# Kernel tuning notes

Measured on AMD Instinct MI355X. Metric: run time of the kernel, lower is better.

The kernel has to match this reference:

```python
"""Two-layer hybrid decoder trunk: interleaved and parallel token mixers, macaron SwiGLU, memory cross-attention.

Inputs:  x (BATCH, SEQ, D_MODEL) float32, mem (BATCH, 256, D_MODEL) float32, and per-layer parameters
         stacked on a leading layer axis (even-layer / odd-layer mixer parameters on their own axes).
Output:  (BATCH, SEQ, D_MODEL) float32.

Layer l (all mixing causal):
  x += 1/2 * SwiGLU_1(RMSNorm(x))
  even l: x += W_out [ sliding-window GQA + sinks + ALiBi heads | stick-breaking heads ](RMSNorm(x) @ W_in)
  odd  l: x += W_out DilatedMixture_{(128,1),(512,4),(2048,16)}(RMSNorm(x) @ W_in)
  x += CrossAttn(RMSNorm(x), RMSNorm(mem))      (4 heads into 256 memory tokens)
  x += 1/2 * SwiGLU_2(RMSNorm(x))
"""
import jax, jax.numpy as jnp
from jax import lax
import numpy as np

D_MODEL = 1024
BATCH = 4
SEQ = 4096
DEPTH = 2

HEAD_DIM = 64
BLOCK = 128
A_Q_HEADS = 8
A_KV_HEADS = 2
A_GROUP = A_Q_HEADS // A_KV_HEADS
A_WINDOW = 128
B_HEADS = 8
C_HEADS = 16
C_PATTERNS = ((128, 1), (512, 4), (2048, 16))
MEM_LEN = 256
X_HEADS = 4
X_HEAD_DIM = D_MODEL // X_HEADS
D_FF = 2816
RMS_EPS = 1e-6

A_Q_W = A_Q_HEADS * HEAD_DIM
A_KV_W = A_KV_HEADS * HEAD_DIM
B_W = B_HEADS * HEAD_DIM
EVEN_IN = A_Q_W + 2 * A_KV_W + 3 * B_W
EVEN_MIX = A_Q_W + B_W
ODD_IN = 3 * C_HEADS * HEAD_DIM
ODD_MIX = C_HEADS * HEAD_DIM


def rms_norm(x, g):
    xf = x.astype(jnp.float32)
    y = xf * lax.rsqrt(jnp.mean(xf * xf, axis=-1, keepdims=True) + RMS_EPS)
    return (y * g.astype(jnp.float32)).astype(x.dtype)


def alibi_slopes(n_heads):
    return jnp.asarray(2.0 ** (-8.0 * np.arange(1, n_heads + 1) / n_heads), dtype=jnp.float32)


def swiglu_ffn(x, w_gu, w_down):
    gate, up = jnp.split(x @ w_gu, 2, axis=-1)
    return (jax.nn.silu(gate) * up) @ w_down


def banded_attention(q, k, v, slopes, max_dist, step, sinks=None):
    b, l, hkv, g, dh = q.shape
    nb = -(-l // BLOCK)
    lp = nb * BLOCK
    pad = lp - l
    qb = jnp.pad(q, ((0, 0), (0, pad), (0, 0), (0, 0), (0, 0))).reshape(b, nb, BLOCK, hkv, g, dh)
    kv_pad = ((0, 0), (BLOCK, pad), (0, 0), (0, 0))
    k = jnp.pad(k, kv_pad).reshape(b, nb + 1, BLOCK, hkv, dh)
    v = jnp.pad(v, kv_pad).reshape(b, nb + 1, BLOCK, hkv, dh)
    kb = jnp.concatenate([k[:, :-1], k[:, 1:]], axis=2)
    vb = jnp.concatenate([v[:, :-1], v[:, 1:]], axis=2)
    s = jnp.einsum('bnqhgd,bnkhd->bnhgqk', qb, kb).astype(jnp.float32) * (dh ** -0.5)
    dist = jnp.arange(BLOCK)[:, None] + BLOCK - jnp.arange(2 * BLOCK)[None, :]
    kpos = jnp.arange(nb)[:, None] * BLOCK - BLOCK + jnp.arange(2 * BLOCK)[None, :]
    valid = (dist >= 0) & (dist <= max_dist) & (kpos[:, None, :] >= 0)
    bias = -(slopes.astype(jnp.float32) * step)[:, :, None, None] * dist.astype(jnp.float32)
    s = jnp.where(valid[None, :, None, None], s + bias[None, None], -jnp.inf)
    m = jnp.max(s, axis=-1)
    if sinks is not None:
        sk = sinks.astype(jnp.float32)[..., None]
        m = jnp.maximum(m, sk)
    p = jnp.exp(s - m[..., None])
    denom = jnp.sum(p, axis=-1)
    if sinks is not None:
        denom = denom + jnp.exp(sk - m)
    o = jnp.einsum('bnhgqk,bnkhd->bnqhgd', (p / denom[..., None]).astype(v.dtype), vb)
    lse = m + jnp.log(denom)
    o = o.reshape(b, lp, hkv, g, dh)[:, :l]
    lse = jnp.moveaxis(lse, -1, 2).reshape(b, lp, hkv, g)[:, :l]
    return o, lse


def stick_breaking_attention(q, k, v):
    b, s, h, dh = q.shape
    nb = s // BLOCK
    qb = q.reshape(b, nb, BLOCK, h, dh).transpose(1, 0, 2, 3, 4)
    spos = jnp.arange(s)
    scale = dh ** -0.5

    def one_block(args):
        i, qi = args
        z = jnp.einsum('bqhd,bkhd->bhqk', qi, k).astype(jnp.float32) * scale
        tpos = i * BLOCK + jnp.arange(BLOCK)
        strict = spos[None, :] < tpos[:, None]
        log_keep = jnp.where(strict, jax.nn.log_sigmoid(-z), 0.0)
        log_after = lax.cumsum(log_keep, axis=3, reverse=True) - log_keep
        a = jnp.where(strict, jnp.exp(jax.nn.log_sigmoid(z) + log_after), 0.0)
        return jnp.einsum('bhqk,bkhd->bqhd', a.astype(v.dtype), v)

    o = lax.map(one_block, (jnp.arange(nb), qb))
    return o.transpose(1, 0, 2, 3, 4).reshape(b, s, h, dh)


def dilated_attention(q, k, v, slopes):
    b, s, h, dh = q.shape
    outs, lses = [], []
    for window, dil in C_PATTERNS:
        sp = -(-s // dil) * dil
        ls = sp // dil

        def strided(t):
            t = jnp.pad(t, ((0, 0), (0, sp - s), (0, 0), (0, 0)))
            return t.reshape(b, ls, dil, h, dh).transpose(0, 2, 1, 3, 4).reshape(b * dil, ls, h, dh)

        o, lse = banded_attention(strided(q)[:, :, :, None], strided(k), strided(v),
                                  slopes[:, None], window // dil, dil)
        o = o[:, :, :, 0].reshape(b, dil, ls, h, dh).transpose(0, 2, 1, 3, 4).reshape(b, sp, h, dh)[:, :s]
        lse = lse[..., 0].reshape(b, dil, ls, h).transpose(0, 2, 1, 3).reshape(b, sp, h)[:, :s]
        outs.append(o)
        lses.append(lse)
    w = jax.nn.softmax(jnp.stack(lses), axis=0)
    o = jnp.sum(w[..., None] * jnp.stack(outs).astype(jnp.float32), axis=0)
    return o.astype(q.dtype)


def even_mixer(h, w_in, q_gain, k_gain, sinks, w_out):
    b, s, _ = h.shape
    cuts = np.cumsum([A_Q_W, A_KV_W, A_KV_W, B_W, B_W]).tolist()
    qa, ka, va, qb, kb, vb = jnp.split(h @ w_in, cuts, axis=-1)
    qa = rms_norm(qa.reshape(b, s, A_KV_HEADS, A_GROUP, HEAD_DIM), q_gain)
    ka = rms_norm(ka.reshape(b, s, A_KV_HEADS, HEAD_DIM), k_gain)
    va = va.reshape(b, s, A_KV_HEADS, HEAD_DIM)
    slopes_a = alibi_slopes(A_Q_HEADS).reshape(A_KV_HEADS, A_GROUP)
    o_a, _ = banded_attention(qa, ka, va, slopes_a, A_WINDOW - 1, 1,
                              sinks.reshape(A_KV_HEADS, A_GROUP))
    o_b = stick_breaking_attention(qb.reshape(b, s, B_HEADS, HEAD_DIM),
                                   kb.reshape(b, s, B_HEADS, HEAD_DIM),
                                   vb.reshape(b, s, B_HEADS, HEAD_DIM))
    o = jnp.concatenate([o_a.reshape(b, s, A_Q_W), o_b.reshape(b, s, B_W)], axis=-1)
    return o @ w_out


def odd_mixer(h, w_in, q_gain, k_gain, w_out):
    b, s, _ = h.shape
    qkv = (h @ w_in).reshape(b, s, 3, C_HEADS, HEAD_DIM)
    q = rms_norm(qkv[:, :, 0], q_gain)
    k = rms_norm(qkv[:, :, 1], k_gain)
    o = dilated_attention(q, k, qkv[:, :, 2], alibi_slopes(C_HEADS))
    return o.reshape(b, s, ODD_MIX) @ w_out


def memory_cross_attention(h, m, w_q, w_kv, q_gain, k_gain, w_o):
    b, s, _ = h.shape
    q = rms_norm((h @ w_q).reshape(b, s, X_HEADS, X_HEAD_DIM), q_gain)
    kv = (m @ w_kv).reshape(b, m.shape[1], 2, X_HEADS, X_HEAD_DIM)
    k = rms_norm(kv[:, :, 0], k_gain)
    v = kv[:, :, 1]
    sc = jnp.einsum('bqhd,bkhd->bhqk', q, k).astype(jnp.float32) * (X_HEAD_DIM ** -0.5)
    p = jax.nn.softmax(sc, axis=-1).astype(v.dtype)
    o = jnp.einsum('bhqk,bkhd->bqhd', p, v).reshape(b, s, X_HEADS * X_HEAD_DIM)
    return o @ w_o


def setup_inputs(seed: int = 0) -> dict:
    key = jax.random.key(seed)
    k = jax.random.split(key, 25)
    n_even = (DEPTH + 1) // 2
    n_odd = DEPTH // 2
    f32 = jnp.float32

    def dense(kk, shape, fan_in):
        return jax.random.normal(kk, shape, f32) * (fan_in ** -0.5)

    def gain(kk, shape):
        return 1.0 + 0.02 * jax.random.normal(kk, shape, f32)

    return {
        'x': jax.random.normal(k[0], (BATCH, SEQ, D_MODEL), f32),
        'mem': jax.random.normal(k[1], (BATCH, MEM_LEN, D_MODEL), f32),
        'ffn1_norm': gain(k[2], (DEPTH, D_MODEL)),
        'ffn1_w_gu': dense(k[3], (DEPTH, D_MODEL, 2 * D_FF), D_MODEL),
        'ffn1_w_down': dense(k[4], (DEPTH, D_FF, D_MODEL), D_FF),
        'mix_norm': gain(k[5], (DEPTH, D_MODEL)),
        'ev_w_in': dense(k[6], (n_even, D_MODEL, EVEN_IN), D_MODEL),
        'ev_q_gain': gain(k[7], (n_even, HEAD_DIM)),
        'ev_k_gain': gain(k[8], (n_even, HEAD_DIM)),
        'ev_sinks': 0.5 * jax.random.normal(k[9], (n_even, A_Q_HEADS), f32),
        'ev_w_out': dense(k[10], (n_even, EVEN_MIX, D_MODEL), EVEN_MIX),
        'od_w_in': dense(k[11], (n_odd, D_MODEL, ODD_IN), D_MODEL),
        'od_q_gain': gain(k[12], (n_odd, HEAD_DIM)),
        'od_k_gain': gain(k[13], (n_odd, HEAD_DIM)),
        'od_w_out': dense(k[14], (n_odd, ODD_MIX, D_MODEL), ODD_MIX),
        'xa_norm': gain(k[15], (DEPTH, D_MODEL)),
        'xa_mem_norm': gain(k[16], (DEPTH, D_MODEL)),
        'xa_w_q': dense(k[17], (DEPTH, D_MODEL, X_HEADS * X_HEAD_DIM), D_MODEL),
        'xa_w_kv': dense(k[18], (DEPTH, D_MODEL, 2 * X_HEADS * X_HEAD_DIM), D_MODEL),
        'xa_q_gain': gain(k[19], (DEPTH, X_HEAD_DIM)),
        'xa_k_gain': gain(k[20], (DEPTH, X_HEAD_DIM)),
        'xa_w_o': dense(k[21], (DEPTH, X_HEADS * X_HEAD_DIM, D_MODEL), X_HEADS * X_HEAD_DIM),
        'ffn2_norm': gain(k[22], (DEPTH, D_MODEL)),
        'ffn2_w_gu': dense(k[23], (DEPTH, D_MODEL, 2 * D_FF), D_MODEL),
        'ffn2_w_down': dense(k[24], (DEPTH, D_FF, D_MODEL), D_FF),
    }


def reference(x, mem, ffn1_norm, ffn1_w_gu, ffn1_w_down, mix_norm,
              ev_w_in, ev_q_gain, ev_k_gain, ev_sinks, ev_w_out,
              od_w_in, od_q_gain, od_k_gain, od_w_out,
              xa_norm, xa_mem_norm, xa_w_q, xa_w_kv, xa_q_gain, xa_k_gain, xa_w_o,
              ffn2_norm, ffn2_w_gu, ffn2_w_down):
    for layer in range(DEPTH):
        x = x + 0.5 * swiglu_ffn(rms_norm(x, ffn1_norm[layer]), ffn1_w_gu[layer], ffn1_w_down[layer])
        h = rms_norm(x, mix_norm[layer])
        if layer % 2 == 0:
            j = layer // 2
            x = x + even_mixer(h, ev_w_in[j], ev_q_gain[j], ev_k_gain[j], ev_sinks[j], ev_w_out[j])
        else:
            j = layer // 2
            x = x + odd_mixer(h, od_w_in[j], od_q_gain[j], od_k_gain[j], od_w_out[j])
        x = x + memory_cross_attention(rms_norm(x, xa_norm[layer]), rms_norm(mem, xa_mem_norm[layer]),
                                       xa_w_q[layer], xa_w_kv[layer], xa_q_gain[layer],
                                       xa_k_gain[layer], xa_w_o[layer])
        x = x + 0.5 * swiglu_ffn(rms_norm(x, ffn2_norm[layer]), ffn2_w_gu[layer], ffn2_w_down[layer])
    return x
```

## Files before the change

kernel.hip:

```cpp
#include <hip/hip_runtime.h>
#include <hip/hip_cooperative_groups.h>
#include <cstdio>
#include <cstdint>
namespace cg = cooperative_groups;

#define DI __device__ __forceinline__
typedef unsigned short bf16_t;
typedef short bf16x8 __attribute__((ext_vector_type(8)));
typedef short s16x4 __attribute__((ext_vector_type(4)));
typedef float f32x16 __attribute__((ext_vector_type(16)));
typedef __bf16 bf2_t __attribute__((ext_vector_type(2)));
typedef float f2_t __attribute__((ext_vector_type(2)));
typedef short v4i16_t __attribute__((ext_vector_type(4)));
#define MFMA(a, b, c) __builtin_amdgcn_mfma_f32_32x32x16_bf16((a), (b), (c), 0, 0, 0)

constexpr int T = 16384, S = 4096, D = 1024, DFF = 2816, NGU = 5632;
constexpr float EPS = 1e-6f;
constexpr float LOG2E = 1.4426950408889634f;
constexpr float LN2 = 0.6931471805599453f;

constexpr size_t SZ_GU = (size_t)NGU * D * 2, SZ_DN = (size_t)D * DFF * 2, SZ_MM = (size_t)D * D * 2;
constexpr size_t OFF_GU1 = 0;
constexpr size_t OFF_DN1 = OFF_GU1 + 2 * SZ_GU;
constexpr size_t OFF_GU2 = OFF_DN1 + 2 * SZ_DN;
constexpr size_t OFF_DN2 = OFF_GU2 + 2 * SZ_GU;
constexpr size_t OFF_WQ = OFF_DN2 + 2 * SZ_DN;
constexpr size_t OFF_WKV = OFF_WQ + 2 * SZ_MM;
constexpr size_t OFF_WO = OFF_WKV + 4 * SZ_MM;
constexpr size_t OFF_EVIN = OFF_WO + 2 * SZ_MM;
constexpr size_t OFF_EVOUT = OFF_EVIN + (size_t)2304 * D * 2;
constexpr size_t OFF_ODIN = OFF_EVOUT + SZ_MM;
constexpr size_t OFF_ODOUT = OFF_ODIN + (size_t)3072 * D * 2;
constexpr size_t OFF_XB = OFF_ODOUT + SZ_MM;
constexpr size_t OFF_BIG = OFF_XB + (size_t)T * D * 2;
constexpr size_t OFF_MEMB = OFF_BIG + (size_t)T * 3072 * 2;
constexpr size_t OFF_KN = OFF_MEMB + SZ_MM;
constexpr size_t OFF_VT = OFF_KN + 2 * SZ_MM;
constexpr size_t OFF_SSQ = OFF_VT + 2 * SZ_MM;
constexpr size_t OFF_SSQM = OFF_SSQ + (size_t)9 * T * 4;
constexpr size_t OFF_KMAX = OFF_SSQM + 4096;
constexpr size_t OFF_BAR = OFF_KMAX + 256;
constexpr size_t OFF_KF = OFF_BAR + 256;
constexpr size_t WS_NEED = OFF_KF + 2 * SZ_MM;

#ifndef PROBE_MASK
#define PROBE_MASK 0
#endif
#ifndef PROBE_GEMM
#define PROBE_GEMM 0
#endif
constexpr int NTHR = 512;
constexpr int NST = 4;
constexpr int STAGE_B = 32768;
constexpr int OPB = 16384;
constexpr int LDS_BYTES = 131072;

struct Params { const float* in[25]; float* out; char* ws; };

DI unsigned pk2(float a, float b) { f2_t v = {a, b}; bf2_t r = __builtin_convertvector(v, bf2_t); return __builtin_bit_cast(unsigned, r); }
DI float bflo(unsigned w) { return __uint_as_float(w << 16); }
DI float bfhi(unsigned w) { return __uint_as_float(w & 0xffff0000u); }
DI int otid() { int t = threadIdx.x; asm volatile("" : "+v"(t)); return t; }
DI int crow(int i, int h) { return (i & 3) + 8 * (i >> 2) + 4 * h; }
DI float fexp2(float x) { return __builtin_amdgcn_exp2f(x); }
DI float flog2(float x) { return __builtin_amdgcn_logf(x); }

struct WJob { const float* src; bf16_t* dst; const float* gain; int K, N, gu; };

DI int wjob_tiles(int j) {
    if (j < 14) {
        const int kind = j >> 1;
        switch (kind) {
            case 0: case 2: return 16 * 88;
            case 1: case 3: return 44 * 16;
            case 4: return 256;
            case 5: return 512;
            default: return 256;
        }
    }
    if (j == 14) return 16 * 36;
    if (j == 16) return 16 * 48;
    return 256;
}

DI WJob get_wjob(const Params& P, int j) {
    WJob w; w.gain = nullptr; w.gu = 0;
    bf16_t* wsb = (bf16_t*)P.ws;
    if (j < 14) {
        const int kind = j >> 1, l = j & 1;
        switch (kind) {
            case 0: w.src = P.in[3] + (size_t)l * D * NGU; w.dst = (bf16_t*)(P.ws + OFF_GU1 + l * SZ_GU); w.gain = P.in[2] + l * D; w.K = D; w.N = NGU; w.gu = 1; break;
            case 1: w.src = P.in[4] + (size_t)l * DFF * D; w.dst = (bf16_t*)(P.ws + OFF_DN1 + l * SZ_DN); w.K = DFF; w.N = D; w.gu = 2; break;
            case 2: w.src = P.in[23] + (size_t)l * D * NGU; w.dst = (bf16_t*)(P.ws + OFF_GU2 + l * SZ_GU); w.gain = P.in[22] + l * D; w.K = D; w.N = NGU; w.gu = 1; break;
            case 3: w.src = P.in[24] + (size_t)l * DFF * D; w.dst = (bf16_t*)(P.ws + OFF_DN2 + l * SZ_DN); w.K = DFF; w.N = D; w.gu = 2; break;
            case 4: w.src = P.in[17] + (size_t)l * D * D; w.dst = (bf16_t*)(P.ws + OFF_WQ + l * SZ_MM); w.gain = P.in[15] + l * D; w.K = D; w.N = D; w.gu = 2; break;
            case 5: w.src = P.in[18] + (size_t)l * D * 2048; w.dst = (bf16_t*)(P.ws + OFF_WKV + l * 2 * SZ_MM); w.gain = P.in[16] + l * D; w.K = D; w.N = 2048; break;
            default: w.src = P.in[21] + (size_t)l * D * D; w.dst = (bf16_t*)(P.ws + OFF_WO + l * SZ_MM); w.K = D; w.N = D; w.gu = 2; break;
        }
    } else if (j == 14) { w.src = P.in[6]; w.dst = (bf16_t*)(P.ws + OFF_EVIN); w.gain = P.in[5]; w.K = D; w.N = 2304; w.gu = 3; }
    else if (j == 15) { w.src = P.in[10]; w.dst = (bf16_t*)(P.ws + OFF_EVOUT); w.K = D; w.N = D; w.gu = 2; }
    else if (j == 16) { w.src = P.in[11]; w.dst = (bf16_t*)(P.ws + OFF_ODIN); w.gain = P.in[5] + D; w.K = D; w.N = 3072; w.gu = 2; }
    else { w.src = P.in[14]; w.dst = (bf16_t*)(P.ws + OFF_ODOUT); w.K = D; w.N = D; w.gu = 2; }
    (void)wsb;
    return w;
}

DI void wconv_tile(const WJob& w, int t, float* sm, int tid, bool act) {
    const int ntn = w.N >> 6; const int tk = t / ntn, tn = t - tk * ntn;
    if (act) {
#pragma unroll
        for (int p = 0; p < 4; ++p) {
            const int kr = p * 16 + (tid >> 4);
            typedef float f32x4nt __attribute__((ext_vector_type(4)));
            const f32x4nt v = __builtin_nontemporal_load((const f32x4nt*)(w.src + (size_t)(tk * 64 + kr) * w.N + tn * 64 + (tid & 15) * 4));
            const float g = w.gain ? w.gain[tk * 64 + kr] : 1.f;
            float* sp = sm + kr * 65 + (tid & 15) * 4;
            sp[0] = v[0] * g; sp[1] = v[1] * g; sp[2] = v[2] * g; sp[3] = v[3] * g;
        }
    }
    __syncthreads();
    if (act) {
        const int n = tid >> 2, kq = tid & 3; const int ng = tn * 64 + n;
        int drow = ng;
        if (w.gu == 1) drow = ng < DFF ? ((ng >> 7) * 256 + (ng & 127)) : (((ng - DFF) >> 7) * 256 + 128 + ((ng - DFF) & 127));
        else if (w.gu >= 2) {
            int a = ng;
            if (w.gu == 3) a = ng < 512 ? ng : ng < 768 ? ng + 512 : ng < 1280 ? ng - 256 : ng;
            drow = (a & ~255) + (((a >> 5) & 1) << 7) + (((a >> 6) & 3) << 5) + (a & 31);
        }
        unsigned o[8];
#pragma unroll
        for (int e = 0; e < 8; ++e) o[e] = pk2(sm[(kq * 16 + 2 * e) * 65 + n], sm[(kq * 16 + 2 * e + 1) * 65 + n]);
        uint4* dp = (uint4*)(w.dst + (size_t)drow * w.K + tk * 64 + kq * 16);
        dp[0] = make_uint4(o[0], o[1], o[2], o[3]); dp[1] = make_uint4(o[4], o[5], o[6], o[7]);
    }
    __syncthreads();
}

DI float wave_sum(float v) {
    v += __shfl_xor(v, 1); v += __shfl_xor(v, 2); v += __shfl_xor(v, 4); v += __shfl_xor(v, 8); v += __shfl_xor(v, 16); v += __shfl_xor(v, 32);
    return v;
}

DI void rowconv(const float* src, bf16_t* dst, float* ssq, int row, int lane) {
    const float* xr = src + (size_t)row * D;
    float ss = 0.f;
#pragma unroll
    for (int p = 0; p < 4; ++p) {
        const float4 v = *(const float4*)(xr + p * 256 + lane * 4);
        ss += v.x * v.x + v.y * v.y + v.z * v.z + v.w * v.w;
        *(uint2*)(dst + (size_t)row * D + p * 256 + lane * 4) = make_uint2(pk2(v.x, v.y), pk2(v.z, v.w));
    }
    ss = wave_sum(ss);
    if (lane == 0) ssq[row] = ss;
}

DI void phase0(const Params& P, char* smem) {
    const int tid = otid(), lane = tid & 63, wid = tid >> 6;
    float* ssq = (float*)(P.ws + OFF_SSQ);
    for (int i = blockIdx.x * NTHR + tid; i < 8 * T; i += gridDim.x * NTHR) ssq[T + i] = 0.f;
    if (blockIdx.x == 0 && tid < 32) ((unsigned*)(P.ws + OFF_KMAX))[tid] = 0u;
    constexpr int NW = 12352 / 2, NX = T / 8, NM = 1024 / 8;
    for (int u = blockIdx.x; u < NW + NX + NM; u += gridDim.x) {
        if (u < NW) {
            const int half = tid >> 8;
            int t = 2 * u + half, j = 0;
            for (; j < 17; ++j) { const int c = wjob_tiles(j); if (t < c) break; t -= c; }
            const WJob w = get_wjob(P, j);
            wconv_tile(w, t, (float*)smem + half * (64 * 65), tid & 255, true);
        } else if (u < NW + NX) {
            rowconv(P.in[0], (bf16_t*)(P.ws + OFF_XB), ssq, (u - NW) * 8 + wid, lane);
        } else {
            rowconv(P.in[1], (bf16_t*)(P.ws + OFF_MEMB), (float*)(P.ws + OFF_SSQM), (u - NW - NX) * 8 + wid, lane);
        }
    }
}

struct GJob {
    const bf16_t* A; const bf16_t* W;
    int lda, ksplit, kextra, K, ntm, ntn, mode;
    const float* rs;
    bf16_t* O; int ldo;
    const float* xin; float* xout; bf16_t* xb; float* ssq_out; float alpha;
    const float* qg; const float* kg; int qn_end, kn_end;
    bf16_t* vt;
};

typedef __attribute__((address_space(3))) unsigned* ldsu_t;
typedef const __attribute__((address_space(1))) unsigned* glbu_t;
DI void glds16(const bf16_t* g, char* l) { __builtin_amdgcn_global_load_lds((glbu_t)(const void*)g, (ldsu_t)(void*)l, 16, 0, 0); }

DI void gemm_tile(const GJob& J, int t, char* smem, bool dry) {
    const int tid = otid(), lane = tid & 63, wid = tid >> 6, wr = wid >> 2, wc = wid & 3;
    const int r = lane & 31, h = lane >> 5;
    int tm, tn;
    { const int gsz = 32 * J.ntn; const int g = t / gsz; const int rem = t - g * gsz; const int rows = min(32, J.ntm - g * 32); tn = rem / rows; tm = g * 32 + (rem - tn * rows); }
    const int lrow = wid * 16 + (lane >> 2);
    const int csw = ((lane & 3) ^ ((lane >> 4) & 3)) * 8;
    const bf16_t* Ag = J.A + (size_t)(tm * 256 + lrow) * J.lda + csw;
    const bf16_t* Wg = J.W + (size_t)(tn * 256 + lrow) * J.K + csw;
    const size_t astr = (size_t)128 * J.lda, wstr = (size_t)128 * J.K;
    char* lb = smem + tid * 16;
    const int nk = J.K >> 5;
#define GLDS(kt, buf) do { const int k0_ = (kt) * 32; const int ka_ = k0_ + (k0_ >= J.ksplit ? J.kextra : 0); char* l_ = lb + (buf) * STAGE_B; \
        glds16(Ag + ka_, l_); glds16(Ag + astr + ka_, l_ + 8192); glds16(Wg + k0_, l_ + OPB); glds16(Wg + wstr + k0_, l_ + OPB + 8192); } while (0)
    f32x16 acc[4][2];
#pragma unroll
    for (int a = 0; a < 4; ++a)
// ... 266 lines not shown
                    }
                }
        }
    }
};

template <class Epi, class Sched, bool ALIGN_EPI = false, bool SP2 = false>
__device__ __forceinline__ void gemm_phase(PG8_LAS unsigned char* lds, const Gemm g, const Sched& S, const Epi& E) {
    const int tid = otid(), wid = __builtin_amdgcn_readfirstlane(tid >> 6), lane = tid & 63, wr = wid >> 2, wc = wid & 3, fr = lane & 15, fq = lane >> 4;
    const int K = g.K, nt = K / BK;
    unsigned voffA[2], voffB[2];
#pragma unroll
    for (int i = 0; i < 2; ++i) { int R, C; stage_rc(tid * 16 + i * 8192, R, C); const int Rb = Epi::PERM ? ((R & ~31) + perm32(R & 31)) : R;
        voffA[i] = (unsigned)(R * g.lda + C) * 2u; voffB[i] = (unsigned)(Rb * K + C) * 2u; }
    const size_t kstep = (size_t)(BK * 2);
    const size_t hstepA = (size_t)HALF * g.lda * 2, hstepB = (size_t)HALF * K * 2;
    const size_t tstepA = 2 * hstepA, tstepB = 2 * hstepB;
    const unsigned ldsw = (unsigned)wid * 1024u;
    const int aoff = lds_byte(wr * 64 + fr, fq * 8), boff = lds_byte(wc * 32 + fr, fq * 8);
#define PG8_SA(b, h) (((b) * 2 + (h)) * HTB)
#define PG8_SB(b, h) ((4 + (b) * 2 + (h)) * HTB)
#define PG8_STAGE(bufoff, gbase, voff) do { _Pragma("unroll") for (int _i = 0; _i < 2; ++_i) \
        __builtin_amdgcn_global_load_lds((const unsigned*)((const char*)(gbase) + (voff)[_i]), (PG8_LAS unsigned*)(lds + (bufoff) + ldsw + _i * 8192), 16, 0, 0); } while (0)
#define PG8_LDA(dst, b, h) do { _Pragma("unroll") for (int m = 0; m < 4; ++m) _Pragma("unroll") for (int k = 0; k < 2; ++k) dst[m][k] = *(const PG8_LAS bf16x8*)(lds + PG8_SA(b, h) + aoff + m * 2048 + k * 1024); } while (0)
#define PG8_LDB(dst, b, h) do { _Pragma("unroll") for (int n = 0; n < 2; ++n) _Pragma("unroll") for (int k = 0; k < 2; ++k) dst[n][k] = *(const PG8_LAS bf16x8*)(lds + PG8_SB(b, h) + boff + n * 2048 + k * 1024); } while (0)
#define PG8_MMA(ai, bj, At, Bt) do { __builtin_amdgcn_s_setprio(1); _Pragma("unroll") for (int m = 0; m < 4; ++m) _Pragma("unroll") for (int n = 0; n < 2; ++n) _Pragma("unroll") for (int k = 0; k < 2; ++k) \
        acc[ai][bj][m][n] = __builtin_amdgcn_mfma_f32_16x16x32_bf16(Bt[n][k], At[m][k], acc[ai][bj][m][n], 0, 0, 0); __builtin_amdgcn_s_setprio(0); } while (0)
#define PG8_WAIT_V(n) asm volatile("s_waitcnt vmcnt(" #n ")" ::: "memory")
#define PG8_WAIT_L(n) asm volatile("s_waitcnt lgkmcnt(" #n ")" ::: "memory")
#define PG8_BAR __builtin_amdgcn_s_barrier()
#define PG8_SCHED __builtin_amdgcn_sched_barrier(0)
    Unit cur, nxt; int ui = 0;
    if (!S.next(0, cur)) return;
    f32x4 acc[2][2][4][2];
#pragma unroll
    for (int a = 0; a < 2; ++a)
#pragma unroll
        for (int b = 0; b < 2; ++b)
#pragma unroll
            for (int m = 0; m < 4; ++m)
#pragma unroll
                for (int n = 0; n < 2; ++n) acc[a][b][m][n] = (f32x4){0.f, 0.f, 0.f, 0.f};
    bf16x8 At[4][2], B0[2][2], B1[2][2];
    const char* cA = (const char*)g.A + (size_t)cur.pm * tstepA; const char* cB = (const char*)g.Bt + (size_t)cur.pn * tstepB;
    S.a_ready(cur);
    if constexpr (SP2) {
        PG8_STAGE(PG8_SB(0, 0), cB, voffB); PG8_STAGE(PG8_SB(0, 1), cB + hstepB, voffB); PG8_STAGE(PG8_SA(0, 0), cA, voffA); PG8_STAGE(PG8_SA(0, 1), cA + hstepA, voffA);
        if (wr == 1) PG8_BAR;
        PG8_WAIT_V(2); PG8_BAR;
        PG8_STAGE(PG8_SB(1, 0), cB + kstep, voffB); PG8_STAGE(PG8_SA(1, 0), cA + kstep, voffA); PG8_STAGE(PG8_SB(1, 1), cB + hstepB + kstep, voffB);
        PG8_WAIT_V(6); PG8_BAR;
    } else {
        PG8_STAGE(PG8_SB(0, 0), cB, voffB); PG8_STAGE(PG8_SA(0, 0), cA, voffA); PG8_STAGE(PG8_SB(0, 1), cB + hstepB, voffB); PG8_STAGE(PG8_SA(0, 1), cA + hstepA, voffA);
        if (wr == 1) PG8_BAR;
        PG8_WAIT_V(4); PG8_BAR;
        PG8_STAGE(PG8_SB(1, 0), cB + kstep, voffB); PG8_STAGE(PG8_SA(1, 0), cA + kstep, voffA); PG8_STAGE(PG8_SB(1, 1), cB + hstepB + kstep, voffB);
        PG8_WAIT_V(6); PG8_BAR;
    }
    for (;;) {
        const bool has_next = S.next(ui + 1, nxt);
        const char* nA = has_next ? (const char*)g.A + (size_t)nxt.pm * tstepA : cA; const char* nB = has_next ? (const char*)g.Bt + (size_t)nxt.pn * tstepB : cB;
        for (int t = 0; t < nt; t += 2) {
            const bool last = (t == nt - 2);
            const char* a1 = cA + (size_t)(t + 1) * kstep;
            const char* a2 = last ? nA : cA + (size_t)(t + 2) * kstep; const char* b2 = last ? nB : cB + (size_t)(t + 2) * kstep;
            const char* a3 = a2 + kstep; const char* b3 = b2 + kstep;
            if (last && has_next) S.a_ready(nxt);
            if constexpr (SP2) {
            PG8_LDB(B0, 0, 0); PG8_LDB(B1, 0, 1); PG8_SCHED; PG8_LDA(At, 0, 0); PG8_STAGE(PG8_SA(1, 1), a1 + hstepA, voffA);
            PG8_WAIT_V(8); PG8_WAIT_L(0); PG8_BAR; PG8_MMA(0, 0, At, B0); PG8_MMA(0, 1, At, B1); PG8_BAR; PG8_SCHED;
            PG8_LDA(At, 0, 1); PG8_STAGE(PG8_SB(0, 0), b2, voffB); PG8_STAGE(PG8_SB(0, 1), b2 + hstepB, voffB); PG8_STAGE(PG8_SA(0, 0), a2, voffA);
            PG8_WAIT_V(8); PG8_WAIT_L(0); PG8_BAR; PG8_MMA(1, 0, At, B0); PG8_MMA(1, 1, At, B1); PG8_BAR; PG8_SCHED;
            PG8_LDB(B0, 1, 0); PG8_LDB(B1, 1, 1); PG8_SCHED; PG8_LDA(At, 1, 0); PG8_STAGE(PG8_SA(0, 1), a2 + hstepA, voffA);
            PG8_WAIT_V(8); PG8_WAIT_L(0); PG8_BAR; PG8_MMA(0, 0, At, B0); PG8_MMA(0, 1, At, B1); PG8_BAR; PG8_SCHED;
            PG8_LDA(At, 1, 1); PG8_STAGE(PG8_SB(1, 0), b3, voffB); PG8_STAGE(PG8_SB(1, 1), b3 + hstepB, voffB); PG8_STAGE(PG8_SA(1, 0), a3, voffA);
            PG8_WAIT_V(8); PG8_WAIT_L(0); PG8_BAR; PG8_MMA(1, 0, At, B0); PG8_MMA(1, 1, At, B1); PG8_BAR; PG8_SCHED;
            } else {
            PG8_LDB(B0, 0, 0); PG8_SCHED; PG8_LDA(At, 0, 0); PG8_STAGE(PG8_SA(1, 1), a1 + hstepA, voffA);
            PG8_WAIT_L(8); PG8_BAR; PG8_WAIT_L(0); PG8_MMA(0, 0, At, B0); PG8_BAR; PG8_SCHED;
            PG8_LDB(B1, 0, 1); PG8_STAGE(PG8_SB(0, 0), b2, voffB);
            PG8_BAR; PG8_WAIT_L(0); PG8_MMA(0, 1, At, B1); PG8_BAR;
            PG8_LDA(At, 0, 1); PG8_STAGE(PG8_SA(0, 0), a2, voffA);
            PG8_BAR; PG8_WAIT_L(0); PG8_MMA(1, 0, At, B0); PG8_BAR; PG8_SCHED;
            PG8_STAGE(PG8_SB(0, 1), b2 + hstepB, voffB);
            PG8_WAIT_V(6); PG8_BAR; PG8_MMA(1, 1, At, B1); PG8_BAR;
            PG8_LDB(B0, 1, 0); PG8_SCHED; PG8_LDA(At, 1, 0); PG8_STAGE(PG8_SA(0, 1), a2 + hstepA, voffA);
            PG8_WAIT_L(8); PG8_BAR; PG8_WAIT_L(0); PG8_MMA(0, 0, At, B0); PG8_BAR; PG8_SCHED;
            PG8_LDB(B1, 1, 1); PG8_STAGE(PG8_SB(1, 0), b3, voffB);
            PG8_BAR; PG8_WAIT_L(0); PG8_MMA(0, 1, At, B1); PG8_BAR;
            PG8_LDA(At, 1, 1); PG8_STAGE(PG8_SA(1, 0), a3, voffA);
            PG8_BAR; PG8_WAIT_L(0); PG8_MMA(1, 0, At, B0); PG8_BAR; PG8_SCHED;
            PG8_STAGE(PG8_SB(1, 1), b3 + hstepB, voffB);
            PG8_WAIT_V(6); PG8_BAR; PG8_MMA(1, 1, At, B1); PG8_BAR;
            }
        }
        if constexpr (ALIGN_EPI) { if (wr == 0) PG8_BAR; }
        if constexpr (!Epi::AFTER_DRAIN) { E(acc, cur, wr, wc, fr, fq); S.done(cur); }
        if (!has_next) break;
#pragma unroll
        for (int a = 0; a < 2; ++a)
#pragma unroll
            for (int b = 0; b < 2; ++b)
#pragma unroll
                for (int m = 0; m < 4; ++m)
#pragma unroll
                    for (int n = 0; n < 2; ++n) acc[a][b][m][n] = (f32x4){0.f, 0.f, 0.f, 0.f};
        cur = nxt; cA = nA; cB = nB; ++ui;
        if constexpr (ALIGN_EPI) { if (wr == 1) PG8_BAR; }
    }
    PG8_WAIT_V(0);
    if constexpr (!ALIGN_EPI) { if (wr == 0) PG8_BAR; }
    PG8_BAR;
    if constexpr (Epi::AFTER_DRAIN) { E.fused(acc, cur, wr, wc, fr, fq, lds, wid, lane); S.done(cur); }
#undef PG8_SA
#undef PG8_SB
#undef PG8_STAGE
#undef PG8_LDA
#undef PG8_LDB
#undef PG8_MMA
#undef PG8_WAIT_V
#undef PG8_WAIT_L
#undef PG8_BAR
#undef PG8_SCHED
}
}

#define KV_DECL uint4 rk0, rk1, rk2, rk3, rv0, rv1, rv2, rv3
#define KV_LOAD(kb_, dil_) do { const int kk_ = lane >> 3; \
    const bf16_t* p0_ = qkv + (rowb + min(max((kb_) + (dil_) * kk_, 0), S - 1)) * ld + (lane & 7) * 8; \
    const bf16_t* p1_ = qkv + (rowb + min(max((kb_) + (dil_) * (kk_ + 8), 0), S - 1)) * ld + (lane & 7) * 8; \
    const bf16_t* p2_ = qkv + (rowb + min(max((kb_) + (dil_) * (kk_ + 16), 0), S - 1)) * ld + (lane & 7) * 8; \
    const bf16_t* p3_ = qkv + (rowb + min(max((kb_) + (dil_) * (kk_ + 24), 0), S - 1)) * ld + (lane & 7) * 8; \
    rk0 = *(const uint4*)(p0_ + kcol); rk1 = *(const uint4*)(p1_ + kcol); rk2 = *(const uint4*)(p2_ + kcol); rk3 = *(const uint4*)(p3_ + kcol); \
    rv0 = *(const uint4*)(p0_ + vcol); rv1 = *(const uint4*)(p1_ + vcol); rv2 = *(const uint4*)(p2_ + vcol); rv3 = *(const uint4*)(p3_ + vcol); } while (0)
#define KV_STORE() do { char* wp_ = vl + (lane >> 3) * 144 + (lane & 7) * 16; \
    *(uint4*)(wp_) = rk0; *(uint4*)(wp_ + 8 * 144) = rk1; *(uint4*)(wp_ + 16 * 144) = rk2; *(uint4*)(wp_ + 24 * 144) = rk3; \
    *(uint4*)(wp_ + 4608) = rv0; *(uint4*)(wp_ + 4608 + 8 * 144) = rv1; *(uint4*)(wp_ + 4608 + 16 * 144) = rv2; *(uint4*)(wp_ + 4608 + 24 * 144) = rv3; } while (0)

DI bf16x8 v_frag(const char* vbase, int s, int dt) {
    typedef __attribute__((address_space(3))) v4i16_t* lp_t;
    const char* a = vbase + s * (16 * 144) + dt * 64;
    const s16x4 lo = __builtin_bit_cast(s16x4, __builtin_amdgcn_ds_read_tr16_b64_v4i16((lp_t)(a)));
    const s16x4 hi = __builtin_bit_cast(s16x4, __builtin_amdgcn_ds_read_tr16_b64_v4i16((lp_t)(a + 8 * 144)));
    return __builtin_shufflevector(lo, hi, 0, 1, 2, 3, 4, 5, 6, 7);
}

template <int OFF> DI bf16x8 pack8v(const f32x16& p) {
    typedef unsigned u32x4 __attribute__((ext_vector_type(4)));
    u32x4 w; w[0] = pk2(p[OFF + 0], p[OFF + 1]); w[1] = pk2(p[OFF + 2], p[OFF + 3]); w[2] = pk2(p[OFF + 4], p[OFF + 5]); w[3] = pk2(p[OFF + 6], p[OFF + 7]);
    return __builtin_bit_cast(bf16x8, w);
}

DI void win_attn_wave(bf16_t* qkv, int ld, int b, int qcol, int kcol, int vcol, int tq0, int qstride,
                      float slope2, float m_init, float l_init, int mode, char* vl, int lane, bool dry) {
    const int r = lane & 31, h = lane >> 5;
    const size_t rowb = (size_t)b * S;
    const int tq = tq0 + qstride * r;
    const int tqlast = tq0 + qstride * 31;
    bf16x8 qf[4];
    {
        const bf16_t* qp = qkv + (rowb + tq) * ld + qcol + h * 32;
#pragma unroll
        for (int ks = 0; ks < 4; ++ks) qf[ks] = *(const bf16x8*)(qp + ks * 8);
    }
    f32x16 o0, o1;
#pragma unroll
    for (int i = 0; i < 16; ++i) { o0[i] = 0.f; o1[i] = 0.f; }
    float m = m_init, l = (h == 0) ? l_init : 0.f;
    const float sc2 = 0.125f * LOG2E;
    const int i16 = lane & 15;
    const char* vbase = vl + 4608 + (4 * h + (i16 >> 2)) * 144 + (16 * ((lane >> 4) & 1) + 4 * (i16 & 3)) * 2;
    const int npat = mode ? 3 : 1;
    const char* kfp = vl + r * 144 + h * 64;
    KV_DECL;
    for (int pi = 0; pi < npat; ++pi) {
        int dil, W, kfirst, nt;
        if (!mode) { dil = 1; W = 127; kfirst = tq0 - 128; nt = 5; }
        else if (pi == 0) { dil = 1; W = 128; kfirst = tq0 - 128; nt = 20; }
        else if (pi == 1) { dil = 4; W = 512; kfirst = tq0 - 512; nt = 8; }
        else { dil = 16; W = 2048; kfirst = tq0 - 2048; nt = 5; }
        const int step = 32 * dil;
        int t0 = 0;
        { const int need = -kfirst - 31 * dil; if (need > 0) t0 = (need + step - 1) / step; }
        if (t0 >= nt) continue;
        KV_LOAD(kfirst + t0 * step, dil);
        for (int tile = t0; tile < nt; ++tile) {
            const int kb = kfirst + tile * step;
            KV_STORE();
            asm volatile("" ::: "memory");
            if (tile + 1 < nt) KV_LOAD(kb + step, dil);
            f32x16 s;
#pragma unroll
            for (int i = 0; i < 16; ++i) s[i] = 0.f;
#pragma unroll
            for (int ks = 0; ks < 4; ++ks) s = MFMA(*(const bf16x8*)(kfp + ks * 16), qf[ks], s);
            f32x16 sv; float mloc = -INFINITY;
            const int d0 = tq - kb - 4 * h * dil;
            const unsigned wlim = (unsigned)min(W, tq);
#pragma unroll
            for (int i = 0; i < 16; ++i) {
                const int diff = d0 - dil * crow(i, 0);
                const float sb = s[i] * sc2 - slope2 * (float)diff;
                sv[i] = ((unsigned)diff <= wlim) ? sb : -INFINITY;
                mloc = fmaxf(mloc, sv[i]);
            }
            mloc = fmaxf(mloc, __shfl_xor(mloc, 32));
            const float mn = fmaxf(m, mloc);
            float ps = 0.f;
#pragma unroll
            for (int i = 0; i < 16; ++i) { sv[i] = fexp2(sv[i] - mn); ps += sv[i]; }
            if (__builtin_amdgcn_ballot_w64(mn != m) != 0) {
                const float alpha = fexp2(m - mn);
                l *= alpha;
#pragma unroll
                for (int i = 0; i < 16; ++i) { o0[i] *= alpha; o1[i] *= alpha; }
                m = mn;
            }
            l += ps;
            const bf16x8 p0 = pack8v<0>(sv), p1 = pack8v<8>(sv);
            o0 = MFMA(v_frag(vbase, 0, 0), p0, o0);
            o0 = MFMA(v_frag(vbase, 1, 0), p1, o0);
            o1 = MFMA(v_frag(vbase, 0, 1), p0, o1);
            o1 = MFMA(v_frag(vbase, 1, 1), p1, o1);
            asm volatile("" ::: "memory");
        }
    }
    const float lt = l + __shfl_xor(l, 32);
    const float inv = 1.f / lt;
    if (dry) { if (o0[0] + o1[0] + lt == 12345.678f) qkv[0] = 1; return; }
    bf16_t* op = qkv + (rowb + tq) * ld + qcol + 4 * h;
#pragma unroll
    for (int g = 0; g < 4; ++g) {
        *(uint2*)(op + 8 * g) = make_uint2(pk2(o0[4 * g] * inv, o0[4 * g + 1] * inv), pk2(o0[4 * g + 2] * inv, o0[4 * g + 3] * inv));
        *(uint2*)(op + 32 + 8 * g) = make_uint2(pk2(o1[4 * g] * inv, o1[4 * g + 1] * inv), pk2(o1[4 * g + 2] * inv, o1[4 * g + 3] * inv));
    }
}

DI void stick_wave(bf16_t* qkv, int ld, int b, int qcol, int kcol, int vcol, int qt, char* vl, int lane, bool dry) {
    const int r = lane & 31, h = lane >> 5;
    const size_t rowb = (size_t)b * S;
    const int tq = qt * 32 + r;
    bf16x8 qf[4];
    {
        const bf16_t* qp = qkv + (rowb + tq) * ld + qcol + h * 32;
#pragma unroll
        for (int ks = 0; ks < 4; ++ks) qf[ks] = *(const bf16x8*)(qp + ks * 8);
    }
    f32x16 o0, o1;
#pragma unroll
    for (int i = 0; i < 16; ++i) { o0[i] = 0.f; o1[i] = 0.f; }
    float R = 1.f;
    const int i16 = lane & 15;
    const char* vbase = vl + 4608 + (4 * h + (i16 >> 2)) * 144 + (16 * ((lane >> 4) & 1) + 4 * (i16 & 3)) * 2;
    const char* kfp = vl + r * 144 + h * 64;
    KV_DECL;
    KV_LOAD(qt * 32, 1);
    for (int tile = qt; tile >= 0; --tile) {
        KV_STORE();
        asm volatile("" ::: "memory");
        if (tile > 0) KV_LOAD((tile - 1) * 32, 1);
        f32x16 s;
#pragma unroll
        for (int i = 0; i < 16; ++i) s[i] = 0.f;
#pragma unroll
        for (int ks = 0; ks < 4; ++ks) s = MFMA(*(const bf16x8*)(kfp + ks * 16), qf[ks], s);
        const bool diag = (tile == qt);
        f32x16 sg, kp;
#pragma unroll
        for (int i = 0; i < 16; ++i) {
            const float z2 = fminf(s[i] * (0.125f * LOG2E), 80.f);
            const float t = fexp2(z2);
            const float k = __builtin_amdgcn_rcpf(1.f + t);
            kp[i] = k; sg[i] = t * k;
        }
        if (diag) {
#pragma unroll
            for (int i = 0; i < 16; ++i) { const bool strict = crow(i, h) < r; kp[i] = strict ? kp[i] : 1.f; sg[i] = strict ? sg[i] : 0.f; }
        }
        float G[4], PG[4], both[4];
#pragma unroll
        for (int g = 0; g < 4; ++g) { G[g] = (kp[4 * g] * kp[4 * g + 1]) * (kp[4 * g + 2] * kp[4 * g + 3]); PG[g] = __shfl_xor(G[g], 32); both[g] = G[g] * PG[g]; }
        float Sx[4];
        Sx[3] = 1.f; Sx[2] = both[3]; Sx[1] = both[3] * both[2]; Sx[0] = Sx[1] * both[1];
        f32x16 a;
#pragma unroll
        for (int g = 0; g < 4; ++g) {
            float la = R * Sx[g] * (h == 0 ? PG[g] : 1.f);
#pragma unroll
            for (int j = 3; j >= 0; --j) {
                a[4 * g + j] = sg[4 * g + j] * la;
                la *= kp[4 * g + j];
            }
        }
        R *= Sx[0] * both[0];
        const bf16x8 p0 = pack8v<0>(a), p1 = pack8v<8>(a);
        o0 = MFMA(v_frag(vbase, 0, 0), p0, o0);
        o0 = MFMA(v_frag(vbase, 1, 0), p1, o0);
        o1 = MFMA(v_frag(vbase, 0, 1), p0, o1);
        o1 = MFMA(v_frag(vbase, 1, 1), p1, o1);
        asm volatile("" ::: "memory");
        if (__builtin_amdgcn_ballot_w64(R >= 1.17549435e-38f) == 0) break;
    }
    if (dry) { if (o0[0] + o1[0] == 12345.678f) qkv[0] = 1; return; }
    bf16_t* op = qkv + (rowb + tq) * ld + qcol + 4 * h;
#pragma unroll
    for (int g = 0; g < 4; ++g) {
        *(uint2*)(op + 8 * g) = make_uint2(pk2(o0[4 * g], o0[4 * g + 1]), pk2(o0[4 * g + 2], o0[4 * g + 3]));
        *(uint2*)(op + 32 + 8 * g) = make_uint2(pk2(o1[4 * g], o1[4 * g + 1]), pk2(o1[4 * g + 2], o1[4 * g + 3]));
    }
}

DI void attn_even_phase(const Params& P, char* smem, bool dry) {
    const int tid_ = otid(); const int lane = tid_ & 63, wid = tid_ >> 6;
    bf16_t* qkv = (bf16_t*)(P.ws + OFF_BIG);
    char* vl = smem + wid * 9216;
    for (int it = blockIdx.x * 8 + wid; it < 2048 + 4096; it += gridDim.x * 8) {
        if (it < 2048) {
            const int bh = it >> 6, p = it & 63; const int b = bh >> 3, head = bh & 7;
            stick_wave(qkv, 2304, b, 512 + head * 64, 1280 + head * 64, 1792 + head * 64, 127 - p, vl, lane, dry);
            stick_wave(qkv, 2304, b, 512 + head * 64, 1280 + head * 64, 1792 + head * 64, p, vl, lane, dry);
        } else {
            const int v = it - 2048; const int g = v & 3; const int qt = (v >> 2) & 127; const int rest = v >> 9; const int b = rest >> 1, kvh = rest & 1;
            const int head = kvh * 4 + g;
            const float slope = exp2f(-(float)(head + 1));
            const float sink = P.in[9][head];
            win_attn_wave(qkv, 2304, b, head * 64, 1024 + kvh * 64, 1152 + kvh * 64, qt * 32, 1, slope * LOG2E, sink * LOG2E, 1.f, 0, vl, lane, dry);
        }
    }
}

DI void attn_odd_phase(const Params& P, char* smem, bool dry) {
    const int tid_ = otid(); const int lane = tid_ & 63, wid = tid_ >> 6;
    bf16_t* qkv = (bf16_t*)(P.ws + OFF_BIG);
    char* vl = smem + wid * 9216;
    for (int it = blockIdx.x * 8 + wid; it < 8192; it += gridDim.x * 8) {
        const int res16 = it & 15; const int u0 = ((it >> 4) & 7) * 32; const int head = (it >> 7) & 15; const int b = it >> 11;
        const float slope = exp2f(-0.5f * (float)(head + 1));
        win_attn_wave(qkv, 3072, b, head * 64, 1024 + head * 64, 2048 + head * 64, res16 + 16 * u0, 16, slope * LOG2E, -1e30f, 0.f, 1, vl, lane, dry);
    }
}

DI void xattn_wave(bf16_t* qb, const bf16_t* Kn, const bf16_t* VT, const float* qg, float kmax2, int b, int head, int tok0, char* ql, int lane, bool dry) {
    const int r = lane & 31, h = lane >> 5;
    const size_t token = (size_t)b * S + tok0 + r;
    bf16_t* qp = qb + token * D + head * 256 + h * 128;
    float ss = 0.f;
#pragma unroll
    for (int ks = 0; ks < 16; ++ks) {
        const uint4 v = *(const uint4*)(qp + ks * 8);
        const unsigned w[4] = {v.x, v.y, v.z, v.w};
#pragma unroll
        for (int e = 0; e < 4; ++e) { const float a = bflo(w[e]), c = bfhi(w[e]); ss += a * a + c * c; }
    }
    ss += __shfl_xor(ss, 32);
    const float inv = __builtin_amdgcn_rsqf(ss * (1.f / 256.f) + EPS);
    float qq2 = 0.f;
#pragma unroll
    for (int ks = 0; ks < 16; ++ks) {
        const uint4 v = *(const uint4*)(qp + ks * 8);
        const float4 g0 = *(const float4*)(qg + h * 128 + ks * 8), g1 = *(const float4*)(qg + h * 128 + ks * 8 + 4);
        uint4 o;
        o.x = pk2(bflo(v.x) * inv * g0.x, bfhi(v.x) * inv * g0.y); o.y = pk2(bflo(v.y) * inv * g0.z, bfhi(v.y) * inv * g0.w);
        o.z = pk2(bflo(v.z) * inv * g1.x, bfhi(v.z) * inv * g1.y); o.w = pk2(bflo(v.w) * inv * g1.z, bfhi(v.w) * inv * g1.w);
        qq2 += bflo(o.x) * bflo(o.x) + bfhi(o.x) * bfhi(o.x) + bflo(o.y) * bflo(o.y) + bfhi(o.y) * bfhi(o.y)
             + bflo(o.z) * bflo(o.z) + bfhi(o.z) * bfhi(o.z) + bflo(o.w) * bflo(o.w) + bfhi(o.w) * bfhi(o.w);
        *(uint4*)(ql + (ks * 64 + lane) * 16) = o;
    }
    qq2 += __shfl_xor(qq2, 32);
    asm volatile("" ::: "memory");
    const float sc2 = 0.0625f * LOG2E;
    const bf16_t* kp0 = Kn + ((size_t)(b * 4 + head) * 8 * 16 * 64 + lane) * 8;
    const float m = __builtin_amdgcn_sqrtf(qq2 * kmax2) * 1.001f;
    float l = 0.f;
    bf16x8 pf[8][2];
    bf16x8 kc[16], kn[16];
#pragma unroll
    for (int ks = 0; ks < 16; ++ks) kc[ks] = *(const bf16x8*)(kp0 + ks * 512);
#pragma unroll
    for (int tile = 0; tile < 8; ++tile) {
        if (tile < 7) {
#pragma unroll
            for (int ks = 0; ks < 16; ++ks) kn[ks] = *(const bf16x8*)(kp0 + (size_t)(tile + 1) * 16 * 512 + ks * 512);
        }
        f32x16 s, s_b;
#pragma unroll
        for (int i = 0; i < 16; ++i) { s[i] = 0.f; s_b[i] = 0.f; }
#pragma unroll
        for (int ks = 0; ks < 16; ks += 2) {
            const bf16x8 qf0 = *(const bf16x8*)(ql + (ks * 64 + lane) * 16);
            const bf16x8 qf1 = *(const bf16x8*)(ql + ((ks + 1) * 64 + lane) * 16);
            s = MFMA(kc[ks], qf0, s);
            s_b = MFMA(kc[ks + 1], qf1, s_b);
        }
#pragma unroll
        for (int i = 0; i < 16; ++i) s[i] += s_b[i];
#pragma unroll
        for (int i = 0; i < 16; ++i) { s[i] = fexp2((s[i] - m) * sc2); l += s[i]; }
        pf[tile][0] = pack8v<0>(s); pf[tile][1] = pack8v<8>(s);
#pragma unroll
        for (int ks = 0; ks < 16; ++ks) kc[ks] = kn[ks];
    }
    l += __shfl_xor(l, 32);
    const float il = 1.f / l;
    bf16_t* op = qb + token * D + head * 256 + 4 * h;
    const bf16_t* vp0 = VT + (((size_t)(b * 4 + head) * 8 * 8 * 2 * 64) + lane) * 8;
    bf16x8 vc[16], vn[16];
#pragma unroll
    for (int e = 0; e < 16; ++e) vc[e] = *(const bf16x8*)(vp0 + e * 512);
#pragma unroll 1
    for (int dt = 0; dt < 8; ++dt) {
        const int dn = dt < 7 ? dt + 1 : 7;
#pragma unroll
        for (int e = 0; e < 16; ++e) vn[e] = *(const bf16x8*)(vp0 + (size_t)dn * 16 * 512 + e * 512);
        f32x16 o, o_b;
#pragma unroll
        for (int i = 0; i < 16; ++i) { o[i] = 0.f; o_b[i] = 0.f; }
#pragma unroll
        for (int tile = 0; tile < 8; ++tile) { o = MFMA(vc[tile * 2], pf[tile][0], o); o_b = MFMA(vc[tile * 2 + 1], pf[tile][1], o_b); }
#pragma unroll
        for (int i = 0; i < 16; ++i) o[i] += o_b[i];
#pragma unroll
        for (int g = 0; g < 4; ++g)
            if (dry) { if (o[4 * g] == 12345.678f) qb[0] = 1; } else *(uint2*)(op + dt * 32 + 8 * g) = make_uint2(pk2(o[4 * g] * il, o[4 * g + 1] * il), pk2(o[4 * g + 2] * il, o[4 * g + 3] * il));
#pragma unroll
        for (int e = 0; e < 16; ++e) vc[e] = vn[e];
    }
}

DI void xattn_block(bf16_t* qb, const bf16_t* KF, const bf16_t* VF, const float* qg, float kmax2, int b, int head, int qblk, char* smem, int lane, int wid) {
    const int r = lane & 31, h = lane >> 5;
    const size_t token = (size_t)b * S + qblk * 256 + wid * 32 + r;
    bf16_t* qp = qb + token * D + head * 256 + h * 128;
    const bf16_t* kbase = KF + (size_t)(b * 4 + head) * 8 * 8192;
    const bf16_t* vbase = VF + (size_t)(b * 4 + head) * 8 * 8192;
    const int pc0 = (2 * wid) * 512 + lane * 8, pc1 = pc0 + 512;
    char* ld0 = smem + (2 * wid) * 1024 + lane * 16;
#define XA_ISSUE(u_) do { const int u__ = (u_); const bf16_t* src_ = (u__ < 8) ? kbase + (size_t)u__ * 8192 : vbase + (size_t)(u__ - 8) * 8192; \
        char* dst_ = ld0 + (u__ & 3) * 16384; glds16(src_ + pc0, dst_); glds16(src_ + pc1, dst_ + 1024); } while (0)
    __syncthreads();
    XA_ISSUE(0); XA_ISSUE(1); XA_ISSUE(2);
    uint4 qraw[16];
    float ss = 0.f;
#pragma unroll
    for (int ks = 0; ks < 16; ++ks) {
        qraw[ks] = *(const uint4*)(qp + ks * 8);
        const uint4 v = qraw[ks];
        ss += bflo(v.x) * bflo(v.x) + bfhi(v.x) * bfhi(v.x) + bflo(v.y) * bflo(v.y) + bfhi(v.y) * bfhi(v.y)
            + bflo(v.z) * bflo(v.z) + bfhi(v.z) * bfhi(v.z) + bflo(v.w) * bflo(v.w) + bfhi(v.w) * bfhi(v.w);
    }
    ss += __shfl_xor(ss, 32);
    const float inv = __builtin_amdgcn_rsqf(ss * (1.f / 256.f) + EPS);
    float qq2 = 0.f;
    bf16x8 qf[16];
#pragma unroll
    for (int ks = 0; ks < 16; ++ks) {
        const uint4 v = qraw[ks];
        const float4 g0 = *(const float4*)(qg + h * 128 + ks * 8), g1 = *(const float4*)(qg + h * 128 + ks * 8 + 4);
        uint4 o;
        o.x = pk2(bflo(v.x) * inv * g0.x, bfhi(v.x) * inv * g0.y); o.y = pk2(bflo(v.y) * inv * g0.z, bfhi(v.y) * inv * g0.w);
        o.z = pk2(bflo(v.z) * inv * g1.x, bfhi(v.z) * inv * g1.y); o.w = pk2(bflo(v.w) * inv * g1.z, bfhi(v.w) * inv * g1.w);
        qq2 += bflo(o.x) * bflo(o.x) + bfhi(o.x) * bfhi(o.x) + bflo(o.y) * bflo(o.y) + bfhi(o.y) * bfhi(o.y)
             + bflo(o.z) * bflo(o.z) + bfhi(o.z) * bfhi(o.z) + bflo(o.w) * bflo(o.w) + bfhi(o.w) * bfhi(o.w);
        qf[ks] = __builtin_bit_cast(bf16x8, o);
    }
    qq2 += __shfl_xor(qq2, 32);
    const float sc2 = 0.0625f * LOG2E;
    const float m = __builtin_amdgcn_sqrtf(qq2 * kmax2) * 1.001f;
    float l = 0.f;
    bf16x8 pf[8][2];
    const char* fr0 = smem + lane * 16;
#pragma unroll
    for (int u = 0; u < 8; ++u) {
        asm volatile("s_waitcnt vmcnt(4)" ::: "memory");
        __builtin_amdgcn_s_barrier();
        XA_ISSUE(u + 3);
        const char* sl = fr0 + (u & 3) * 16384;
        f32x16 s, s_b;
#pragma unroll
        for (int i = 0; i < 16; ++i) { s[i] = 0.f; s_b[i] = 0.f; }
#pragma unroll
        for (int ks = 0; ks < 16; ks += 2) {
            s = MFMA(*(const bf16x8*)(sl + ks * 1024), qf[ks], s);
            s_b = MFMA(*(const bf16x8*)(sl + (ks + 1) * 1024), qf[ks + 1], s_b);
        }
#pragma unroll
        for (int i = 0; i < 16; ++i) { s[i] = fexp2((s[i] + s_b[i] - m) * sc2); l += s[i]; }
        pf[u][0] = pack8v<0>(s); pf[u][1] = pack8v<8>(s);
    }
    l += __shfl_xor(l, 32);
    const float il = 1.f / l;
    bf16_t* op = qb + token * D + head * 256 + 4 * h;
// ... 176 lines not shown
```

Before: 2.178 ms.

## Split dilated-mixture attention across waves per pattern with LDS-merged softmax state

The odd-layer dilated attention is restructured so that each block handles a 256-token span of one head. The three dilation patterns run in separate stages, each with 5 KV tiles per wave. Partial softmax state (m, l, and the output accumulator) is kept in a new LDS staging area and merged online across stages, with block barriers between them. This evens out per-wave work compared with one wave looping over all three patterns (33 tiles). It costs extra LDS, three barriers per item, and half-occupied waves in the last stage where only 16 queries are active.

```diff
diff --git a/kernel.hip b/kernel.hip
--- a/kernel.hip
+++ b/kernel.hip
@@ -53,7 +53,7 @@
 constexpr int NST = 4;
 constexpr int STAGE_B = 32768;
 constexpr int OPB = 16384;
-constexpr int LDS_BYTES = 131072;
+constexpr int LDS_BYTES = 147456;
 
 struct Params { const float* in[25]; float* out; char* ws; };
 
@@ -626,14 +626,14 @@
 }
 
 DI void win_attn_wave(bf16_t* qkv, int ld, int b, int qcol, int kcol, int vcol, int tq0, int qstride,
-                      float slope2, float m_init, float l_init, int mode, char* vl, int lane, bool dry) {
+                      float slope2, float m_init, float l_init, int pat, char* vl, int lane, bool dry,
+                      int nq = 32, float* st = nullptr, int tloc0 = 0, int tlstride = 0, int stage = 0) {
     const int r = lane & 31, h = lane >> 5;
     const size_t rowb = (size_t)b * S;
     const int tq = tq0 + qstride * r;
-    const int tqlast = tq0 + qstride * 31;
     bf16x8 qf[4];
     {
-        const bf16_t* qp = qkv + (rowb + tq) * ld + qcol + h * 32;
+        const bf16_t* qp = qkv + (rowb + min(tq, S - 1)) * ld + qcol + h * 32;
 #pragma unroll
         for (int ks = 0; ks < 4; ++ks) qf[ks] = *(const bf16x8*)(qp + ks * 8);
     }
@@ -644,15 +644,14 @@
     const float sc2 = 0.125f * LOG2E;
     const int i16 = lane & 15;
     const char* vbase = vl + 4608 + (4 * h + (i16 >> 2)) * 144 + (16 * ((lane >> 4) & 1) + 4 * (i16 & 3)) * 2;
-    const int npat = mode ? 3 : 1;
     const char* kfp = vl + r * 144 + h * 64;
     KV_DECL;
-    for (int pi = 0; pi < npat; ++pi) {
-        int dil, W, kfirst, nt;
-        if (!mode) { dil = 1; W = 127; kfirst = tq0 - 128; nt = 5; }
-        else if (pi == 0) { dil = 1; W = 128; kfirst = tq0 - 128; nt = 20; }
-        else if (pi == 1) { dil = 4; W = 512; kfirst = tq0 - 512; nt = 8; }
-        else { dil = 16; W = 2048; kfirst = tq0 - 2048; nt = 5; }
+    for (int pi = 0; pi < 1; ++pi) {
+        int dil, W, kfirst; const int nt = 5;
+        if (pat < 0) { dil = 1; W = 127; kfirst = tq0 - 128; }
+        else if (pat == 0) { dil = 1; W = 128; kfirst = tq0 - 128; }
+        else if (pat == 1) { dil = 4; W = 512; kfirst = tq0 - 512; }
+        else { dil = 16; W = 2048; kfirst = tq0 - 2048; }
         const int step = 32 * dil;
         int t0 = 0;
         { const int need = -kfirst - 31 * dil; if (need > 0) t0 = (need + step - 1) / step; }
@@ -699,7 +698,34 @@
             asm volatile("" ::: "memory");
         }
     }
-    const float lt = l + __shfl_xor(l, 32);
+    float lt = l + __shfl_xor(l, 32);
+    if (st) {
+        const bool act = r < nq;
+        float* sp = st + (tloc0 + tlstride * r) * 68;
+        if (act) {
+            if (stage > 0) {
+                const float ms = sp[64], ls = sp[65];
+                const float mn = fmaxf(ms, m);
+                const float as = fexp2(ms - mn), aw = fexp2(m - mn);
+                lt = ls * as + lt * aw; m = mn;
+#pragma unroll
+                for (int g = 0; g < 4; ++g) {
+                    const float4 a = *(const float4*)(sp + 8 * g + 4 * h), c = *(const float4*)(sp + 32 + 8 * g + 4 * h);
+                    o0[4 * g] = a.x * as + o0[4 * g] * aw; o0[4 * g + 1] = a.y * as + o0[4 * g + 1] * aw; o0[4 * g + 2] = a.z * as + o0[4 * g + 2] * aw; o0[4 * g + 3] = a.w * as + o0[4 * g + 3] * aw;
+                    o1[4 * g] = c.x * as + o1[4 * g] * aw; o1[4 * g + 1] = c.y * as + o1[4 * g + 1] * aw; o1[4 * g + 2] = c.z * as + o1[4 * g + 2] * aw; o1[4 * g + 3] = c.w * as + o1[4 * g + 3] * aw;
+                }
+            }
+            if (stage < 2) {
+                if (h == 0) { sp[64] = m; sp[65] = lt; }
+#pragma unroll
+                for (int g = 0; g < 4; ++g) {
+                    *(float4*)(sp + 8 * g + 4 * h) = make_float4(o0[4 * g], o0[4 * g + 1], o0[4 * g + 2], o0[4 * g + 3]);
+                    *(float4*)(sp + 32 + 8 * g + 4 * h) = make_float4(o1[4 * g], o1[4 * g + 1], o1[4 * g + 2], o1[4 * g + 3]);
+                }
+            }
+        }
+        if (stage < 2 || !act) return;
+    }
     const float inv = 1.f / lt;
     if (dry) { if (o0[0] + o1[0] + lt == 12345.678f) qkv[0] = 1; return; }
     bf16_t* op = qkv + (rowb + tq) * ld + qcol + 4 * h;
@@ -798,7 +824,7 @@
             const int head = kvh * 4 + g;
             const float slope = exp2f(-(float)(head + 1));
             const float sink = P.in[9][head];
-            win_attn_wave(qkv, 2304, b, head * 64, 1024 + kvh * 64, 1152 + kvh * 64, qt * 32, 1, slope * LOG2E, sink * LOG2E, 1.f, 0, vl, lane, dry);
+            win_attn_wave(qkv, 2304, b, head * 64, 1024 + kvh * 64, 1152 + kvh * 64, qt * 32, 1, slope * LOG2E, sink * LOG2E, 1.f, -1, vl, lane, dry);
         }
     }
 }
@@ -807,10 +833,22 @@
     const int tid_ = otid(); const int lane = tid_ & 63, wid = tid_ >> 6;
     bf16_t* qkv = (bf16_t*)(P.ws + OFF_BIG);
     char* vl = smem + wid * 9216;
-    for (int it = blockIdx.x * 8 + wid; it < 8192; it += gridDim.x * 8) {
-        const int res16 = it & 15; const int u0 = ((it >> 4) & 7) * 32; const int head = (it >> 7) & 15; const int b = it >> 11;
-        const float slope = exp2f(-0.5f * (float)(head + 1));
-        win_attn_wave(qkv, 3072, b, head * 64, 1024 + head * 64, 2048 + head * 64, res16 + 16 * u0, 16, slope * LOG2E, -1e30f, 0.f, 1, vl, lane, dry);
+    float* st = (float*)(smem + 8 * 9216);
+    for (int it = blockIdx.x; it < 1024; it += gridDim.x) {
+        const int span = it & 15, head = (it >> 4) & 15, b = it >> 8; const int t0 = span * 256;
+        const float slope2 = exp2f(-0.5f * (float)(head + 1)) * LOG2E;
+        const int qc = head * 64, kc = 1024 + head * 64, vc = 2048 + head * 64;
+        __syncthreads();
+        win_attn_wave(qkv, 3072, b, qc, kc, vc, t0 + 32 * wid, 1, slope2, -1e30f, 0.f, 0, vl, lane, dry, 32, st, 32 * wid, 1, 0);
+        __syncthreads();
+        { const int r4 = wid >> 1, hf = wid & 1;
+          win_attn_wave(qkv, 3072, b, qc, kc, vc, t0 + r4 + 128 * hf, 4, slope2, -1e30f, 0.f, 1, vl, lane, dry, 32, st, r4 + 128 * hf, 4, 1); }
+        __syncthreads();
+#pragma unroll 1
+        for (int k = 0; k < 2; ++k) {
+            const int r16 = 2 * wid + k;
+            win_attn_wave(qkv, 3072, b, qc, kc, vc, t0 + r16, 16, slope2, -1e30f, 0.f, 2, vl, lane, dry, 16, st, r16, 16, 2);
+        }
     }
 }
 
```

Result: no change. 2.147 ms (-1.5%).
